# Kernel optimization log

Measured on AMD Instinct MI355X. Metric: run time of the kernel, lower is better.

The kernel has to match this reference:

```python
import math
import jax
import jax.numpy as jnp
from jax import lax
import numpy as np

D_MODEL = 1024
BATCH = 4
SEQ = 4096
DEPTH = 4

N_META = 16
NORM_EPS = 1e-6
CHUNK = 128
CONV_K = 4
N_BRANCH = 4

RWKV_WIDTH = D_MODEL
RWKV_HEAD = 64
RWKV_HEADS = RWKV_WIDTH // RWKV_HEAD
RWKV_W_RANK = 64
RWKV_A_RANK = 64
RWKV_G_RANK = 128
RWKV_V_RANK = 32
RWKV_LN_EPS = 64e-5

SSM_WIDTH = D_MODEL
SSM_HEAD = 64
SSM_HEADS = SSM_WIDTH // SSM_HEAD
SSM_GROUPS = 4
SSM_STATE = 128

RET_HEADS = 8
RET_QK_WIDTH = D_MODEL // 2
RET_V_WIDTH = D_MODEL
RET_QK_HEAD = RET_QK_WIDTH // RET_HEADS
RET_V_HEAD = RET_V_WIDTH // RET_HEADS
ROPE_BASE = 10000.0

LRU_WIDTH = D_MODEL
LRU_BLOCKS = 8
LRU_BLOCK = LRU_WIDTH // LRU_BLOCKS
LRU_C = 8.0

FFN_HIDDEN = -(-8 * D_MODEL // (3 * 256)) * 256

RWKV_SIZES = (RWKV_WIDTH, RWKV_WIDTH, RWKV_WIDTH, RWKV_W_RANK, RWKV_A_RANK, RWKV_G_RANK)
SSM_XBC = SSM_WIDTH + 2 * SSM_GROUPS * SSM_STATE
SSM_SIZES = (SSM_WIDTH, SSM_XBC, SSM_HEADS)
RET_SIZES = (RET_QK_WIDTH, RET_QK_WIDTH, RET_V_WIDTH, RET_V_WIDTH)
LRU_SIZES = (LRU_WIDTH, LRU_WIDTH)
GROUP_SIZES = (sum(RWKV_SIZES), sum(SSM_SIZES), sum(RET_SIZES), sum(LRU_SIZES), N_BRANCH * D_MODEL)
IN_WIDTH = sum(GROUP_SIZES)


def _split(p, sizes):
    return jnp.split(p, np.cumsum(sizes)[:-1].tolist(), axis=-1)


def rms_norm(x, w, eps=NORM_EPS):
    x32 = x.astype(jnp.float32)
    y = x32 * lax.rsqrt(jnp.mean(x32 * x32, axis=-1, keepdims=True) + eps)
    return (y * w.astype(jnp.float32)).astype(x.dtype)


def causal_conv(x, w, b):
    y = lax.conv_general_dilated(x, w[:, None, :].astype(x.dtype), window_strides=(1,),
                                 padding=[(CONV_K - 1, 0)], dimension_numbers=('NWC', 'WIO', 'NWC'),
                                 feature_group_count=x.shape[-1])
    return y + b


def token_shift(p):
    return jnp.pad(p, ((0, 0), (1, 0), (0, 0)))[:, :-1]


def pad_front(t, n):
    return jnp.pad(t, ((0, 0), (n, 0)) + ((0, 0),) * (t.ndim - 2))


def segsum(a):
    n = a.shape[-1]
    cs = jnp.cumsum(a, axis=-1)
    diff = cs[..., :, None] - cs[..., None, :]
    return jnp.where(jnp.tril(jnp.ones((n, n), bool)), diff, -jnp.inf)


def rope(x, pos):
    half = x.shape[-1] // 2
    freq = jnp.power(ROPE_BASE, -jnp.arange(half, dtype=jnp.float32) / half)
    ang = pos[:, None] * freq[None, :]
    cos, sin = jnp.cos(ang)[None, :, None, :], jnp.sin(ang)[None, :, None, :]
    x1, x2 = x[..., :half], x[..., half:]
    return jnp.concatenate([x1 * cos - x2 * sin, x2 * cos + x1 * sin], axis=-1)


def rwkv7_mix(p, mu, w2, a2, g2, vec, r_k, v_first, vres):
    p = p.astype(jnp.float32)
    bsz, t_len, _ = p.shape
    p = p + (token_shift(p) - p) * mu
    r, k, v, wd, ad, gd = _split(p, RWKV_SIZES)
    w0, a0, k_k, k_a, ln_w, ln_b = vec
    w_log = -jax.nn.softplus(-(w0 + jnp.tanh(wd) @ w2)) - 0.5
    decay = jnp.exp(-jnp.exp(w_log))
    a = jax.nn.sigmoid(a0 + ad @ a2)
    g = jax.nn.sigmoid(gd) @ g2
    v_own = v
    if vres is not None:
        v0, v1, v2 = vres
        v = v + (v_first - v) * jax.nn.sigmoid(v0 + (v @ v1) @ v2)

    def hd(t):
        return t.reshape(bsz, t_len, RWKV_HEADS, RWKV_HEAD)

    kk = hd(k * k_k)
    kk = kk / jnp.maximum(jnp.sqrt(jnp.sum(kk * kk, axis=-1, keepdims=True)), 1e-12)
    k = k * (1.0 + (a - 1.0) * k_a)
    r4, w4, k4, v4, a4 = hd(r), hd(decay), hd(k), hd(v), hd(a)

    def step(s, inp):
        r_t, w_t, k_t, v_t, a_t, b_t = inp
        sa = jnp.einsum('bhvk,bhk->bhv', s, a_t)
        s = s * w_t[:, :, None, :] + sa[..., None] * b_t[:, :, None, :] + v_t[..., None] * k_t[:, :, None, :]
        return s, jnp.einsum('bhvk,bhk->bhv', s, r_t)

    s0 = jnp.zeros((bsz, RWKV_HEADS, RWKV_HEAD, RWKV_HEAD), jnp.float32)
    xs = tuple(jnp.moveaxis(t, 1, 0) for t in (r4, w4, k4, v4, -kk, kk * a4))
    _, y = lax.scan(step, s0, xs)
    y = jnp.moveaxis(y, 0, 1)
    mean = jnp.mean(y, axis=-1, keepdims=True)
    var = jnp.mean(jnp.square(y - mean), axis=-1, keepdims=True)
    y = ((y - mean) * lax.rsqrt(var + RWKV_LN_EPS)).reshape(bsz, t_len, RWKV_WIDTH) * ln_w + ln_b
    bonus = jnp.sum(r4 * k4 * r_k, axis=-1, keepdims=True) * v4
    return (y + bonus.reshape(bsz, t_len, RWKV_WIDTH)) * g, v_own


def ssd_mix(p, conv_w, conv_b, dt_bias, a_log, d_skip, norm_w):
    p = p.astype(jnp.float32)
    bsz, t_len, _ = p.shape
    G, E, P, N, L = SSM_GROUPS, SSM_HEADS // SSM_GROUPS, SSM_HEAD, SSM_STATE, CHUNK
    z, xbc, dt = _split(p, SSM_SIZES)
    xbc = jax.nn.silu(causal_conv(xbc, conv_w, conv_b))
    xs, bm, cm = _split(xbc, (SSM_WIDTH, G * N, G * N))
    dt = jax.nn.softplus(dt + dt_bias)
    A = -jnp.exp(a_log.astype(jnp.float32))
    pad = (-t_len) % L
    nc = (t_len + pad) // L

    def chunk(t, *tail):
        return pad_front(t, pad).reshape(bsz, nc, L, *tail)

    x6 = chunk(xs, G, E, P)
    dt5 = chunk(dt, G, E)
    bc = chunk(bm, G, N)
    cc = chunk(cm, G, N)
    dA = jnp.transpose(dt5 * A.reshape(G, E), (0, 3, 4, 1, 2))
    a_cum = jnp.cumsum(dA, axis=-1)
    lmat = jnp.exp(segsum(dA))
    xdt = x6 * dt5[..., None]
    cb = jnp.einsum('bclgn,bcsgn->bcgls', cc, bc)
    y_diag = jnp.einsum('bcgls,bgecls,bcsgep->bclgep', cb, lmat, xdt)
    decay_states = jnp.exp(a_cum[..., -1:] - a_cum)
    states = jnp.einsum('bclgn,bgecl,bclgep->bcgepn', bc, decay_states, xdt)
    states = jnp.concatenate([jnp.zeros_like(states[:, :1]), states], axis=1)
    chunk_decay = jnp.exp(segsum(jnp.pad(a_cum[..., -1], ((0, 0), (0, 0), (0, 0), (1, 0)))))
    states = jnp.einsum('bgezc,bcgepn->bzgepn', chunk_decay, states)[:, :-1]
    y_off = jnp.einsum('bclgn,bcgepn,bgecl->bclgep', cc, states, jnp.exp(a_cum))
    y = y_diag + y_off + x6 * d_skip.reshape(G, E)[..., None]
    y = y.reshape(bsz, nc * L, SSM_WIDTH)[:, pad:] * jax.nn.silu(z)
    yg = y.reshape(bsz, t_len, G, SSM_WIDTH // G)
    yg = yg * lax.rsqrt(jnp.mean(yg * yg, axis=-1, keepdims=True) + 1e-5)
    return yg.reshape(bsz, t_len, SSM_WIDTH) * norm_w


def retention_mix(p):
    p = p.astype(jnp.float32)
    bsz, t_len, _ = p.shape
    H, DK, DV, L = RET_HEADS, RET_QK_HEAD, RET_V_HEAD, CHUNK
    q, k, v, g = _split(p, RET_SIZES)
    pos = jnp.arange(t_len, dtype=jnp.float32)
    q = rope(q.reshape(bsz, t_len, H, DK), pos)
    k = rope(k.reshape(bsz, t_len, H, DK), pos) * (DK ** -0.5)
    v = v.reshape(bsz, t_len, H, DV)
    pad = (-t_len) % L
    nc = (t_len + pad) // L
    qc = pad_front(q, pad).reshape(bsz, nc, L, H, DK)
    kc = pad_front(k, pad).reshape(bsz, nc, L, H, DK)
    vc = pad_front(v, pad).reshape(bsz, nc, L, H, DV)
    log_g = jnp.log1p(-jnp.exp2(-5.0 - jnp.arange(H, dtype=jnp.float32)))
    idx = jnp.arange(L, dtype=jnp.float32)
    rel = idx[:, None] - idx[None, :]
    causal = rel >= 0
    intra = jnp.where(causal, jnp.exp(jnp.where(causal, rel, 0.0)[None] * log_g[:, None, None]), 0.0)
    scores = jnp.einsum('bclhd,bcshd->bchls', qc, kc) * intra
    y_in = jnp.einsum('bchls,bcshe->bclhe', scores, vc)
    k_dec = jnp.exp((L - 1.0 - idx)[None, :] * log_g[:, None])
    q_dec = jnp.exp((idx + 1.0)[None, :] * log_g[:, None])
    chunk_dec = jnp.exp(L * log_g)[None, :, None, None]
    kv = jnp.einsum('bclhd,hl,bclhe->bchde', kc, k_dec, vc)

    def step(r_state, kv_c):
        return chunk_dec * r_state + kv_c, r_state

    _, r_prev = lax.scan(step, jnp.zeros((bsz, H, DK, DV), jnp.float32), jnp.moveaxis(kv, 1, 0))
    y_x = jnp.einsum('bclhd,hl,cbhde->bclhe', qc, q_dec, r_prev)
    y = (y_in + y_x).reshape(bsz, nc * L, H, DV)[:, pad:]
    y = y * lax.rsqrt(jnp.mean(y * y, axis=-1, keepdims=True) + NORM_EPS)
    return jax.nn.silu(g) * y.reshape(bsz, t_len, RET_V_WIDTH)


def rglru_mix(p, conv_w, conv_b, w_gate, b_gate, lam):
    p = p.astype(jnp.float32)
    bsz, t_len, _ = p.shape
    y_in, x_in = _split(p, LRU_SIZES)
    gate = jax.nn.gelu(y_in)
    xc = causal_conv(x_in, conv_w, conv_b)
    xb = xc.reshape(bsz, t_len, LRU_BLOCKS, LRU_BLOCK)
    gates = jnp.einsum('btnc,knce->kbtne', xb, w_gate).reshape(2, bsz, t_len, LRU_WIDTH) + b_gate[:, None, None, :]
    r_gate = jax.nn.sigmoid(gates[0])
    i_gate = jax.nn.sigmoid(gates[1])
    log_a = -LRU_C * r_gate * jax.nn.softplus(-lam)
    a = jnp.exp(log_a)
    u = jnp.sqrt(-jnp.expm1(2.0 * log_a)) * (i_gate * xc)

    def combine(left, right):
        a1, b1 = left
        a2, b2 = right
        return a1 * a2, a2 * b1 + b2

    _, h = lax.associative_scan(combine, (a, u), axis=1)
    return h * gate


def setup_inputs(seed: int = 0) -> dict:
    key = jax.random.key(seed)
    keys = iter(jax.random.split(key, 64))
    f32 = jnp.float32

    def nrm(shape, scale):
        return jax.random.normal(next(keys), shape, f32) * scale

    def uni(shape, lo, hi):
        return jax.random.uniform(next(keys), shape, f32, lo, hi)

    L = DEPTH
    W = RWKV_WIDTH
    dt0 = jnp.exp(uni((L, SSM_HEADS), math.log(1e-3), math.log(1e-1)))
    a_pow = uni((L, LRU_WIDTH), 0.9, 0.999) ** (1.0 / LRU_C)
    rwkv_vec = jnp.stack([uni((L, W), -6.0, -1.0), nrm((L, W), 0.1), 0.85 + nrm((L, W), 0.02),
                          1.0 + nrm((L, W), 0.02), 1.0 + nrm((L, W), 0.02), nrm((L, W), 0.02)], axis=1)
    return {
        "x": nrm((BATCH, SEQ, D_MODEL), 1.0),
        "meta": nrm((N_META, D_MODEL), 1.0),
        "norm_mix": 1.0 + nrm((L, D_MODEL), 0.02),
        "norm_ffn": 1.0 + nrm((L, D_MODEL), 0.02),
# ... rest of the reference not shown
```

## Files before the change

kernel.hip:

```cpp
#include <hip/hip_runtime.h>
#include <hip/hip_cooperative_groups.h>
#include <cstdio>
#include <cstdint>
namespace cg = cooperative_groups;

#define LAS __attribute__((address_space(3)))
typedef unsigned short bf16_t;
typedef short bf16x8 __attribute__((ext_vector_type(8)));
typedef short bf16x4 __attribute__((ext_vector_type(4)));
typedef float f32x4 __attribute__((ext_vector_type(4)));
typedef unsigned u32x4 __attribute__((ext_vector_type(4)));
typedef unsigned u32x2 __attribute__((ext_vector_type(2)));

constexpr int DM = 1024, NB = 4, SEQ = 4096, NMETA = 16, TT = SEQ + NMETA;
constexpr int MMAIN = NB * SEQ;
constexpr int MP = 16640, NTM = MP / 256;
constexpr int INW = 15632, NP = 15872;
constexpr int OFF_SSM = 3328, OFF_RET = 6416, OFF_LRU = 9488, OFF_GATE = 11536, OFF_VLO = 15632;
constexpr int FF = 2816;
constexpr int NLAYER = 4;

constexpr size_t WS_SSQ = 0;
constexpr size_t WS_XBAR = 12u << 20;
constexpr size_t WS_S = 16u << 20;
// ... 354 lines not shown
    { const float* w2g = p.in[6] + (size_t)l * 64 * DM + 64 * h; const float* a2g = p.in[7] + (size_t)l * 64 * DM + 64 * h; const float* g2g = p.in[8] + (size_t)l * 128 * DM + 64 * h;
      for (int idx = tid; idx < 64 * 64; idx += 512) { const int k = idx >> 6, n = idx & 63; W2T[n * 72 + k] = (bf16_t)f2bf(w2g[k * DM + n]); A2T[n * 72 + k] = (bf16_t)f2bf(a2g[k * DM + n]); }
      for (int idx = tid; idx < 128 * 64; idx += 512) { const int k = idx >> 6, n = idx & 63; G2T[n * 136 + k] = (bf16_t)f2bf(g2g[k * DM + n]); }
      if (l >= 1) { const float* v2g = p.in[13] + (size_t)(l - 1) * 32 * DM + 64 * h; for (int idx = tid; idx < 32 * 64; idx += 512) { const int k = idx >> 6, n = idx & 63; V2T[n * 40 + k] = (bf16_t)f2bf(v2g[k * DM + n]); } } }
    if (tid < 192) MU[tid] = mu[(tid >> 6) * 1024 + 64 * h + (tid & 63)];
    if (tid < 64) { W0L[tid] = vec[64 * h + tid]; A0L[tid] = vec[DM + 64 * h + tid]; V0L[tid] = l >= 1 ? v0[64 * h + tid] : 0.f; }
    f32x4 sT[4];
#pragma unroll
    for (int i = 0; i < 4; ++i) sT[i] = (f32x4){0.f, 0.f, 0.f, 0.f};
    int l32 = lane & 31, thalf = lane >> 5; const int hc0 = 64 * h + l32, hc1 = hc0 + 32;
    const float kk_c0 = vec[2 * DM + hc0], ka_c0 = vec[3 * DM + hc0], lnw_c0 = vec[4 * DM + hc0], lnb_c0 = vec[5 * DM + hc0], rk_c0 = rk[hc0];
    const float kk_c1 = vec[2 * DM + hc1], ka_c1 = vec[3 * DM + hc1], lnw_c1 = vec[4 * DM + hc1], lnb_c1 = vec[5 * DM + hc1], rk_c1 = rk[hc1];
    auto trow = [&](int t) -> size_t { return (size_t)row_of(b, t < 0 ? 0 : (t >= TT ? TT - 1 : t)); };
    constexpr int RS = 264;
    const int ra0 = tid, ra1 = tid + 512; const int rr0 = ra0 / 24, pc0 = ra0 % 24, rr1 = ra1 / 24, pc1 = ra1 % 24;
    const int gc0 = (pc0 >> 3) * 1024 + 64 * h + 8 * (pc0 & 7), gc1 = (pc1 >> 3) * 1024 + 64 * h + 8 * (pc1 & 7);
    int xtok[3], xpc[3], xdst[3];
#pragma unroll
    for (int j = 0; j < 3; ++j) { const int xa = tid + 512 * j; xtok[j] = xa / 36; xpc[j] = xa % 36; const int pc = xpc[j], tk = xtok[j];
        xdst[j] = pc < 8 ? 140048 + (tk * 72 + 8 * pc) * 2 : (pc < 16 ? 144656 + (tk * 72 + 8 * (pc - 8)) * 2 : (pc < 32 ? 149264 + (tk * 136 + 8 * (pc - 16)) * 2 : 157968 + (tk * 40 + 8 * (pc - 32)) * 2)); }
    u32x4 pfa0, pfa1, pfv, pfx0, pfx1, pfx2;
#define RWKV_PREFETCH(pn) do { const int t0_ = 32 * (pn) - 1; \
        pfa0 = *(const u32x4*)(P + trow(t0_ + rr0) * NP + gc0); if (t0_ + rr0 < 0) pfa0 = (u32x4){0u, 0u, 0u, 0u}; \
        if (ra1 < 792) pfa1 = *(const u32x4*)(P + trow(t0_ + rr1) * NP + gc1); \
        if (tid < 256) pfv = *(const u32x4*)(VFG + trow(t0_ + 1 + (tid >> 3)) * DM + 64 * h + 8 * (tid & 7)); \
        pfx0 = *(const u32x4*)(XLO + trow(t0_ + 1 + xtok[0]) * XLW + 8 * xpc[0]); pfx1 = *(const u32x4*)(XLO + trow(t0_ + 1 + xtok[1]) * XLW + 8 * xpc[1]); \
        if (tid < 128) pfx2 = *(const u32x4*)(XLO + trow(t0_ + 1 + xtok[2]) * XLW + 8 * xpc[2]); } while (0)
    pfa1 = (u32x4){0u, 0u, 0u, 0u}; pfv = pfa1; pfx2 = pfa1;
    RWKV_PREFETCH(0);
    __syncthreads();
    for (int pp = 0; pp < 129; ++pp) {
        *(LAS u32x4*)(RAW + rr0 * RS + 8 * pc0) = pfa0;
        if (ra1 < 792) *(LAS u32x4*)(RAW + rr1 * RS + 8 * pc1) = pfa1;
        if (tid < 256) *(LAS u32x4*)(RAW + (1 + (tid >> 3)) * RS + 192 + 8 * (tid & 7)) = pfv;
        *(LAS u32x4*)(lds + xdst[0]) = pfx0; *(LAS u32x4*)(lds + xdst[1]) = pfx1; if (tid < 128) *(LAS u32x4*)(lds + xdst[2]) = pfx2;
        if (pp + 1 < 129) RWKV_PREFETCH(pp + 1);
        BAR_LDS();
        RELAUNDER();
        typedef float f32x2 __attribute__((ext_vector_type(2)));
        { unsigned cwv[6], pwv[6]; f32x2 m2v[3];
#pragma unroll
          for (int pj = 0; pj < 6; ++pj) { const int grp = pj % 3, i = 4 * wave + 2 * (pj / 3) + thalf, col = 64 * grp + 2 * l32;
              cwv[pj] = *(const LAS unsigned*)(RAW + (i + 1) * RS + col); pwv[pj] = *(const LAS unsigned*)(RAW + i * RS + col); if (pj < 3) m2v[pj] = *(const LAS f32x2*)(MU + col); }
#pragma unroll
          for (int pj = 0; pj < 6; ++pj) { const int grp = pj % 3, i = 4 * wave + 2 * (pj / 3) + thalf;
              const unsigned cw = cwv[pj], pw = pwv[pj]; const f32x2 m2 = m2v[grp];
              const float c0 = __builtin_bit_cast(float, cw << 16), c1 = __builtin_bit_cast(float, cw & 0xffff0000u), p0 = __builtin_bit_cast(float, pw << 16), p1 = __builtin_bit_cast(float, pw & 0xffff0000u);
              LAS float* dst = grp == 0 ? RM : (grp == 1 ? KM : VM); *(LAS f32x2*)(dst + i * 64 + 2 * l32) = (f32x2){c0 + (p0 - c0) * m2.x, c1 + (p1 - c1) * m2.y}; } }
        RELAUNDER();
        { auto s2_tile = [&](int which, int mt, int nt) { f32x4 acc = (f32x4){0.f, 0.f, 0.f, 0.f};
            if (which == 0) { acc = mma32(ldfrag(XW + 16 * mt * 72, 72, r, q), ldfrag(W2T + nt * 16 * 72, 72, r, q), acc); acc = mma32(ldfrag(XW + 16 * mt * 72 + 32, 72, r, q), ldfrag(W2T + nt * 16 * 72 + 32, 72, r, q), acc); }
            else if (which == 1) { acc = mma32(ldfrag(XA + 16 * mt * 72, 72, r, q), ldfrag(A2T + nt * 16 * 72, 72, r, q), acc); acc = mma32(ldfrag(XA + 16 * mt * 72 + 32, 72, r, q), ldfrag(A2T + nt * 16 * 72 + 32, 72, r, q), acc); }
            else if (which == 2) {
#pragma unroll
                for (int ks = 0; ks < 4; ++ks) acc = mma32(ldfrag(XG + 16 * mt * 136 + 32 * ks, 136, r, q), ldfrag(G2T + nt * 16 * 136 + 32 * ks, 136, r, q), acc); }
            else { acc = mma32(ldfrag(XV + 16 * mt * 40, 40, r, q), ldfrag(V2T + nt * 16 * 40, 40, r, q), acc); }
            const int cc = 16 * nt + r;
#pragma unroll
            for (int j = 0; j < 4; ++j) { const int tok = 16 * mt + 4 * q + j; const float x = acc[j];
                if (which == 0) { const float ex = __expf(-(W0L[cc] + x)); WD[tok * 64 + cc] = __expf(-0.6065306597f * __builtin_amdgcn_rcpf(1.f + ex)); }
                else if (which == 1) AG[tok * 64 + cc] = __builtin_amdgcn_rcpf(1.f + __expf(-(A0L[cc] + x)));
                else if (which == 2) GL[tok * 64 + cc] = x;
                else VG[tok * 64 + cc] = __builtin_amdgcn_rcpf(1.f + __expf(-(V0L[cc] + x))); } };
          if (wave < 4) { const int which = wave >> 1;
#pragma unroll
              for (int mt = 0; mt < 2; ++mt)
#pragma unroll
                  for (int tnt = 0; tnt < 2; ++tnt) s2_tile(which, mt, 2 * (wave & 1) + tnt); }
          else { const int mtg = (wave - 4) >> 1;
#pragma unroll
              for (int tnt = 0; tnt < 2; ++tnt) s2_tile(2, mtg, 2 * (wave & 1) + tnt);
              if (l >= 1) {
#pragma unroll
                  for (int tnt = 0; tnt < 2; ++tnt) s2_tile(3, mtg, 2 * (wave & 1) + tnt); } } }
        BAR_LDS();
        RELAUNDER();
#pragma unroll
        for (int rep = 0; rep < 2; ++rep) { const int tok = 4 * wave + 2 * rep + thalf, e0 = tok * 64 + l32, e1 = e0 + 32;
          const float k0 = KM[e0], k1 = KM[e1], a0 = AG[e0], a1 = AG[e1], vv0 = VM[e0], vv1 = VM[e1], r0 = RM[e0], r1 = RM[e1];
          float kka = k0 * kk_c0, kkb = k1 * kk_c1; float n2 = kka * kka + kkb * kkb;
          const float kp0 = k0 * (1.f + (a0 - 1.f) * ka_c0), kp1 = k1 * (1.f + (a1 - 1.f) * ka_c1);
          float bo = r0 * kp0 * rk_c0 + r1 * kp1 * rk_c1;
          n2 = half_sum32(n2); bo = half_sum32(bo);
          const float inv = rsqrtf(fmaxf(n2, 1e-24f)); kka *= inv; kkb *= inv;
          float vp0 = vv0, vp1 = vv1;
          if (l >= 1) { vp0 = vv0 + (bf2f(RAW[(tok + 1) * RS + 192 + l32]) - vv0) * VG[e0]; vp1 = vv1 + (bf2f(RAW[(tok + 1) * RS + 224 + l32]) - vv1) * VG[e1]; }
          KPp[e0] = kp0; KPp[e1] = kp1; VPp[e0] = vp0; VPp[e1] = vp1; APp[e0] = -kka; APp[e1] = -kkb; BPp[e0] = kka * a0; BPp[e1] = kkb * a1; if (l32 == 0) BON[tok] = bo;
          const int t = 32 * pp + tok;
          if (l == 0 && t < TT) { bf16_t* vf = VFG + (size_t)row_of(b, t) * DM; vf[hc0] = (bf16_t)f2bf(vv0); vf[hc1] = (bf16_t)f2bf(vv1); } }
        BAR_LDS();
        RELAUNDER();
        { const int ch = wave >> 2, i0 = 4 * (wave & 3); LAS unsigned char* ob = lds + REG + ch * OPB;
          LAS bf16_t* AT_ = (LAS bf16_t*)(ob + O_AT); LAS bf16_t* RT_ = (LAS bf16_t*)(ob + O_RT); LAS bf16_t* BTl = (LAS bf16_t*)(ob + O_BT); LAS bf16_t* KTl = (LAS bf16_t*)(ob + O_KT);
          LAS bf16_t* BHt = (LAS bf16_t*)(ob + O_BH); LAS bf16_t* KHt = (LAS bf16_t*)(ob + O_KH); LAS bf16_t* VTt = (LAS bf16_t*)(ob + O_VT);
          float Pv[5]; float run = 1.f;
          const LAS float* wdp = WD + 16 * ch * 64 + lane; float wdv[16], pp[17];
#pragma unroll
          for (int j = 0; j < 16; ++j) wdv[j] = wdp[j * 64];
          pp[0] = 1.f;
#pragma unroll
          for (int j = 0; j < 16; ++j) pp[j + 1] = pp[j] * wdv[j];
          const int sel = wave & 3;
          if (sel == 0) { Pv[0] = pp[0]; Pv[1] = pp[1]; Pv[2] = pp[2]; Pv[3] = pp[3]; Pv[4] = pp[4]; }
          else if (sel == 1) { Pv[0] = pp[4]; Pv[1] = pp[5]; Pv[2] = pp[6]; Pv[3] = pp[7]; Pv[4] = pp[8]; }
          else if (sel == 2) { Pv[0] = pp[8]; Pv[1] = pp[9]; Pv[2] = pp[10]; Pv[3] = pp[11]; Pv[4] = pp[12]; }
          else { Pv[0] = pp[12]; Pv[1] = pp[13]; Pv[2] = pp[14]; Pv[3] = pp[15]; Pv[4] = pp[16]; }
          const float Pall = pp[16]; (void)run;
          float av[4], bv[4], kv[4], rv[4], vv[4];
#pragma unroll
          for (int tt = 0; tt < 4; ++tt) { const int e = (16 * ch + i0 + tt) * 64 + lane; av[tt] = APp[e]; bv[tt] = BPp[e]; kv[tt] = KPp[e]; rv[tt] = RM[e]; vv[tt] = VPp[e]; }
#pragma unroll
          for (int tt = 0; tt < 4; ++tt) { const int i = i0 + tt; const float Pi = Pv[1 + tt], Pp = Pv[tt]; const float ip = __builtin_amdgcn_rcpf(Pi), hp = Pall * ip;
              AT_[i * 72 + lane] = (bf16_t)f2bf(av[tt] * Pp); RT_[i * 72 + lane] = (bf16_t)f2bf(rv[tt] * Pi); BTl[i * 72 + lane] = (bf16_t)f2bf(bv[tt] * ip); KTl[i * 72 + lane] = (bf16_t)f2bf(kv[tt] * ip);
              BHt[lane * TS + i] = (bf16_t)f2bf(bv[tt] * hp); KHt[lane * TS + i] = (bf16_t)f2bf(kv[tt] * hp); VTt[lane * TS + i] = (bf16_t)f2bf(vv[tt]); }
          if ((wave & 3) == 0) PC[ch * 64 + lane] = Pall; }
        BAR_LDS();
        RELAUNDER();
        bf16x4 nrb4, rhs4, v4; f32x4 Y;
#define RWKV_PRE(ch) do { LAS unsigned char* ob = lds + REG + (ch) * OPB; \
            const LAS bf16_t* AT_ = (const LAS bf16_t*)(ob + O_AT); const LAS bf16_t* RT_ = (const LAS bf16_t*)(ob + O_RT); const LAS bf16_t* BTl = (const LAS bf16_t*)(ob + O_BT); const LAS bf16_t* KTl = (const LAS bf16_t*)(ob + O_KT); \
            const LAS bf16_t* VTt = (const LAS bf16_t*)(ob + O_VT); \
            f32x4 mk = (f32x4){0.f, 0.f, 0.f, 0.f}, nb = mk, nk = mk; \
            _Pragma("unroll") for (int ks = 0; ks < 2; ++ks) { const bf16x8 fa = ldfrag(AT_ + 32 * ks, 72, r, q), fr_ = ldfrag(RT_ + 32 * ks, 72, r, q), fb = ldfrag(BTl + 32 * ks, 72, r, q), fk = ldfrag(KTl + 32 * ks, 72, r, q); \
                mk = mma32(fk, fa, mk); nb = mma32(fb, fr_, nb); nk = mma32(fk, fr_, nk); } \
            _Pragma("unroll") for (int j = 0; j < 4; ++j) { const int s_ = 4 * q + j; if (!(s_ < r)) mk[j] = 0.f; if (!(s_ <= r)) { nb[j] = 0.f; nk[j] = 0.f; } } \
            const bf16x4 mak4 = cvt4(mk), nrk4 = cvt4(nk); nrb4 = cvt4(nb); \
            v4 = ldfrag4(VTt + 16 * wave * TS, TS, r, q); \
            bf16x4 sb[4]; \
            _Pragma("unroll") for (int kt = 0; kt < 4; ++kt) sb[kt] = cvt4(sT[kt]); \
            f32x4 RHS = (f32x4){0.f, 0.f, 0.f, 0.f}; Y = RHS; \
            RHS = mma16(mak4, v4, RHS); Y = mma16(nrk4, v4, Y); \
            _Pragma("unroll") for (int kt = 0; kt < 4; ++kt) { RHS = mma16(ldfrag4(AT_ + 16 * kt, 72, r, q), sb[kt], RHS); Y = mma16(ldfrag4(RT_ + 16 * kt, 72, r, q), sb[kt], Y); } \
            rhs4 = cvt4(RHS); } while (0)
#define RWKV_FIN(ch) do { LAS unsigned char* ob = lds + REG + (ch) * OPB; \
            const LAS bf16_t* BHt = (const LAS bf16_t*)(ob + O_BH); const LAS bf16_t* KHt = (const LAS bf16_t*)(ob + O_KH); const LAS bf16_t* TTm = (const LAS bf16_t*)(ob + O_TT); \
            f32x4 U = (f32x4){0.f, 0.f, 0.f, 0.f}; U = mma16(ldfrag4(TTm, 24, r, q), rhs4, U); \
            const bf16x4 ub = cvt4(U); \
            Y = mma16(nrb4, ub, Y); \
            _Pragma("unroll") for (int j = 0; j < 4; ++j) YY[(16 * (ch) + 4 * q + j) * 64 + 16 * wave + r] = Y[j]; \
            _Pragma("unroll") for (int kt = 0; kt < 4; ++kt) { const f32x4 pc4 = *(const LAS f32x4*)(PC + (ch) * 64 + 16 * kt + 4 * q); f32x4 s_ = sT[kt] * pc4; \
// ... 136 lines not shown
        for (int lt = 0; lt < 4; ++lt)
#pragma unroll
            for (int j = 0; j < 4; ++j) { const int ll = 16 * lt + 4 * q + j;
#pragma unroll
                for (int pt = 0; pt < 2; ++pt) { const int pp = 16 * (ptb + pt) + r; YL[ll * 264 + 64 * e + pp] = (bf16_t)f2bf(acc1[lt][pt][j] + De * bf2f(XT[swz72(64 * e + pp, ll >> 3) + (ll & 7)])); } }
        u32x4 zreg[4];
#pragma unroll
        for (int rep = 0; rep < 4; ++rep) { const int idx = tid + 512 * rep, ll = idx >> 5, grp = idx & 31, t = 64 * c - 48 + ll;
            zreg[rep] = *(const u32x4*)(P + (size_t)row_of(b, t >= 0 ? t : 0) * NP + OFF_SSM + 256 * g + 8 * grp); }
        { const float a63 = acu[63], sc = __expf(a63); bf16x8 fx[2][2];
#pragma unroll
          for (int pt = 0; pt < 2; ++pt)
#pragma unroll
              for (int ks = 0; ks < 2; ++ks) { float f[8];
                  const f32x4 ac0 = *(const LAS f32x4*)(acu + 32 * ks + 8 * q), ac1 = *(const LAS f32x4*)(acu + 32 * ks + 8 * q + 4), dt0 = *(const LAS f32x4*)(dtv + 32 * ks + 8 * q), dt1 = *(const LAS f32x4*)(dtv + 32 * ks + 8 * q + 4);
#pragma unroll
                  for (int i = 0; i < 8; ++i) { const float as_ = i < 4 ? ac0[i & 3] : ac1[i & 3], ds_ = i < 4 ? dt0[i & 3] : dt1[i & 3]; f[i] = __expf(a63 - as_) * ds_; }
                  fx[pt][ks] = scale8(*(const LAS bf16x8*)(XT + swz72(64 * e + 16 * (ptb + pt) + r, 4 * ks + q)), f); }
#pragma unroll
          for (int nt = 0; nt < 8; ++nt) { const bf16x8 b0 = *(const LAS bf16x8*)(BT + swz72(16 * nt + r, q)), b1 = *(const LAS bf16x8*)(BT + swz72(16 * nt + r, 4 + q));
#pragma unroll
              for (int pt = 0; pt < 2; ++pt) { f32x4 s_ = st[nt][pt] * sc; s_ = mma32(b0, fx[pt][0], s_); s_ = mma32(b1, fx[pt][1], s_); st[nt][pt] = s_; }
              __builtin_amdgcn_sched_barrier(0); } }
        BAR_LDS();
        RELAUNDER();
#pragma unroll
        for (int rep = 0; rep < 4; ++rep) { const int idx = tid + 512 * rep, ll = idx >> 5, grp = idx & 31, t = 64 * c - 48 + ll; float y[8], zz[8];
            unpack8(*(const LAS u32x4*)(YL + ll * 264 + 8 * grp), y);
            const size_t row = (size_t)row_of(b, t >= 0 ? t : 0);
            unpack8(zreg[rep], zz);
            float ss = 0.f;
#pragma unroll
            for (int k = 0; k < 8; ++k) { y[k] *= siluf_(zz[k]); ss += y[k] * y[k]; }
            ss += __shfl_xor(ss, 1); ss += __shfl_xor(ss, 2); ss += __shfl_xor(ss, 4); ss += __shfl_xor(ss, 8); ss += __shfl_xor(ss, 16);
            const float rs = rsqrtf(ss * (1.f / 256.f) + 1e-5f); const float* nwp = normw + 256 * g + 8 * grp;
            u32x4 w; w.x = pk2(y[0] * rs * nwp[0], y[1] * rs * nwp[1]); w.y = pk2(y[2] * rs * nwp[2], y[3] * rs * nwp[3]); w.z = pk2(y[4] * rs * nwp[4], y[5] * rs * nwp[5]); w.w = pk2(y[6] * rs * nwp[6], y[7] * rs * nwp[7]);
            if (t >= 0) *(u32x4*)(YS1 + row * DM + 256 * g + 8 * grp) = w; }
        BAR_LDS();
    }
}
#undef RELAUNDER
#undef SSD_DT_PREFETCH

__device__ __forceinline__ void ret_unit(const KP& p, int b, int h, LAS unsigned char* lds, const int WAVE_U) {
    int tid_ = TIDX; asm volatile("" : "+v"(tid_)); const int tid = tid_, wave = __builtin_amdgcn_readfirstlane(tid >> 6), lane = tid & 63, r = lane & 15, q = lane >> 4;
    const bf16_t* P = (const bf16_t*)(p.ws + WS_P);
    bf16_t* YS2 = (bf16_t*)(p.ws + WS_YS) + (size_t)2 * MP * DM;
    LAS bf16_t* Q = (LAS bf16_t*)(lds + 0); LAS bf16_t* K = (LAS bf16_t*)(lds + 9216); LAS bf16_t* KT = (LAS bf16_t*)(lds + 18432); LAS bf16_t* VT = (LAS bf16_t*)(lds + 27648);
    LAS bf16_t* CB = (LAS bf16_t*)(lds + 46080); LAS bf16_t* YL = (LAS bf16_t*)(lds + 57344);
    const float lg0 = log2f(1.f - exp2f(-5.f - (float)h));
    f32x4 st[4];
#pragma unroll
    for (int i = 0; i < 4; ++i) st[i] = (f32x4){0.f, 0.f, 0.f, 0.f};
    const int f_ = tid & 31, it = tid >> 5; const float freq = powf(10000.f, -(float)f_ / 32.f);
    float lg = lg0;
    for (int c = 0; c < 65; ++c) {
        asm volatile("" : "+v"(lg));
        u32x4 greg[2];
#pragma unroll
        for (int rep = 0; rep < 2; ++rep) { const int idx = tid + 512 * rep, ll = idx >> 4, grp = idx & 15, t = 64 * c - 48 + ll;
            greg[rep] = *(const u32x4*)(P + (size_t)row_of(b, t >= 0 ? t : 0) * NP + OFF_RET + 2048 + 128 * h + 8 * grp); }
#pragma unroll
        for (int rep = 0; rep < 4; ++rep) { const int i = it + 16 * rep, t = 64 * c - 48 + i; float qa = 0.f, qb = 0.f, ka = 0.f, kb = 0.f;
            { const bf16_t* pr = P + (size_t)row_of(b, t >= 0 ? t : 0) * NP + OFF_RET + 64 * h + f_; const float vz = t >= 0 ? 1.f : 0.f; const float q1 = vz * bf2f(pr[0]), q2 = vz * bf2f(pr[32]), k1 = vz * bf2f(pr[512]), k2 = vz * bf2f(pr[544]);
                double rv = (double)((float)t * freq) * 0.15915494309189535; rv -= __builtin_rint(rv); const float rf = (float)rv; const float sn = __builtin_amdgcn_sinf(rf), cs = __builtin_amdgcn_cosf(rf); qa = q1 * cs - q2 * sn; qb = q2 * cs + q1 * sn; ka = (k1 * cs - k2 * sn) * 0.125f; kb = (k2 * cs + k1 * sn) * 0.125f; }
            Q[i * 72 + f_] = (bf16_t)f2bf(qa); Q[i * 72 + 32 + f_] = (bf16_t)f2bf(qb); const bf16_t kab = (bf16_t)f2bf(ka), kbb = (bf16_t)f2bf(kb);
            K[i * 72 + f_] = kab; K[i * 72 + 32 + f_] = kbb; KT[f_ * 72 + i] = kab; KT[(f_ + 32) * 72 + i] = kbb; }
// ... 82 lines not shown
        { float cw0[8], cw1[8], cw2[8], cw3[8], cb[8]; u32x4 raw[5];
          const int i0 = 2 * tg, t0 = 64 * c - 48 + i0;
#pragma unroll
          for (int j = 0; j < 5; ++j) { const int t = t0 - 3 + j; raw[j] = *(const u32x4*)(P + (size_t)row_of(b, t >= 0 ? t : 0) * NP + pcol); if (t < 0) raw[j] = (u32x4){0u, 0u, 0u, 0u}; }
#pragma unroll
          for (int k = 0; k < 8; ++k) { cw0[k] = conv_w[cb8 + k]; cw1[k] = conv_w[DM + cb8 + k]; cw2[k] = conv_w[2 * DM + cb8 + k]; cw3[k] = conv_w[3 * DM + cb8 + k]; cb[k] = conv_b[cb8 + k]; }
#pragma unroll
          for (int ii = 0; ii < 2; ++ii) { const int t = t0 + ii, i = i0 + ii; float x0[8], x1[8], x2[8], x3[8], o[8];
              unpack8(raw[ii], x0); unpack8(raw[ii + 1], x1); unpack8(raw[ii + 2], x2); unpack8(raw[ii + 3], x3);
#pragma unroll
              for (int k = 0; k < 8; ++k) { const float z = cb[k] + cw0[k] * x0[k] + cw1[k] * x1[k] + cw2[k] * x2[k] + cw3[k] * x3[k]; o[k] = t >= 0 ? z : 0.f; }
              u32x4 w; w.x = pk2(o[0], o[1]); w.y = pk2(o[2], o[3]); w.z = pk2(o[4], o[5]); w.w = pk2(o[6], o[7]);
              *(LAS u32x4*)(XC + i * 136 + 8 * cgp) = w; } }
        BAR_LDS();
        { const int lt = wave & 3;
#pragma unroll
          for (int te = 0; te < 2; ++te) { const int et = 2 * (wave >> 2) + te; f32x4 a0 = (f32x4){0.f, 0.f, 0.f, 0.f}, a1 = a0;
#pragma unroll
              for (int ks = 0; ks < 4; ++ks) { const bf16x8 xa = ldfrag(XC + 16 * lt * 136 + 32 * ks, 136, r, q);
                  a0 = mma32(xa, ldfrag(WGT + (16 * et) * 136 + 32 * ks, 136, r, q), a0); a1 = mma32(xa, ldfrag(WGT + (64 + 16 * et) * 136 + 32 * ks, 136, r, q), a1); }
              const int e = 16 * et + r, chn = 128 * n + 64 * hf + e; const float b0 = bg[chn], b1 = bg[DM + chn], spl = softplusf_(-lam[chn]);
#pragma unroll
              for (int j = 0; j < 4; ++j) { const int tok = 16 * lt + 4 * q + j, t = 64 * c - 48 + tok;
                  const float rg = sigmoidf_(a0[j] + b0), ig = sigmoidf_(a1[j] + b1), la = -8.f * rg * spl; float a = __expf(la), u = __builtin_amdgcn_sqrtf(fmaxf(1.f - __expf(2.f * la), 0.f)) * ig * bf2f(XC[tok * 136 + 64 * hf + e]);
                  if (t < 0) { a = 1.f; u = 0.f; }
                  AA[tok * 64 + e] = a; UU[tok * 64 + e] = u; } } }
        BAR_LDS();
        { const int ch = tid & 63; float A = 1.f, H = 0.f;
#pragma unroll
          for (int i = 0; i < 8; ++i) { const float a = AA[(8 * seg + i) * 64 + ch], u = UU[(8 * seg + i) * 64 + ch]; H = a * H + u; A *= a; }
          SEG[(seg * 64 + ch) * 2] = A; SEG[(seg * 64 + ch) * 2 + 1] = H;
          BAR_LDS();
          float hcar = CAR[ch];
          { float sa[7], sh[7];
#pragma unroll
            for (int s2 = 0; s2 < 7; ++s2) { sa[s2] = SEG[(s2 * 64 + ch) * 2]; sh[s2] = SEG[(s2 * 64 + ch) * 2 + 1]; }
#pragma unroll
            for (int s2 = 0; s2 < 7; ++s2) if (s2 < seg) hcar = sa[s2] * hcar + sh[s2]; }
#pragma unroll
          for (int i = 0; i < 8; ++i) { const int tok = 8 * seg + i, t = 64 * c - 48 + tok; hcar = AA[tok * 64 + ch] * hcar + UU[tok * 64 + ch];
              if (t >= 0) { const size_t row = (size_t)row_of(b, t); const float x = bf2f(yin[i]);
                  const float tu = 0.7978845608f * (x + 0.044715f * x * x * x); const float ge = 0.5f * x * (2.f - 2.f * __builtin_amdgcn_rcpf(1.f + __expf(2.f * tu)));
                  YS3[row * DM + chs] = (bf16_t)f2bf(hcar * ge); } }
          BAR_LDS();
          if (seg == 7) CAR[ch] = hcar; }
        BAR_LDS();
    }
}


__device__ __forceinline__ f32x4 skinny_tile(const bf16_t* A, const bf16_t* Bt, int K, int j, LAS unsigned char* lds, int wave, int lane) {
    const int r = lane & 15, q = lane >> 4; f32x4 acc[4];
#pragma unroll
    for (int nt = 0; nt < 4; ++nt) acc[nt] = (f32x4){0.f, 0.f, 0.f, 0.f};
    const bf16_t* ap = A + (size_t)(MMAIN + r) * K + 8 * q; const bf16_t* bp = Bt + (size_t)(64 * j + r) * K + 8 * q;
    const int nks = K / 32;
    for (int ks = wave; ks < nks; ks += 8) { const bf16x8 a = *(const bf16x8*)(ap + 32 * ks);
#pragma unroll
        for (int nt = 0; nt < 4; ++nt) acc[nt] = mma32(a, *(const bf16x8*)(bp + (size_t)16 * nt * K + 32 * ks), acc[nt]); }
    LAS f32x4* red = (LAS f32x4*)lds;
#pragma unroll
    for (int nt = 0; nt < 4; ++nt) red[(wave * 4 + nt) * 64 + lane] = acc[nt];
    __syncthreads();
    f32x4 tot = (f32x4){0.f, 0.f, 0.f, 0.f};
    if (wave < 4) {
#pragma unroll
        for (int w = 0; w < 8; ++w) tot += red[(w * 4 + wave) * 64 + lane]; }
    __syncthreads();
    return tot;
}
__device__ __forceinline__ void skinny_branch(const bf16_t* YS, const bf16_t* br_t, const bf16_t* P, float* Z, bf16_t* ZB, int j, LAS unsigned char* lds, const int WAVE_U) {
// ... 97 lines not shown
__device__ __forceinline__ void subgrid_barrier(unsigned* word, unsigned nblocks, const int WAVE_U) {
    asm volatile("s_waitcnt vmcnt(0)" ::: "memory");
    __syncthreads();
    if (TIDX == 0) {
        __builtin_amdgcn_fence(__ATOMIC_RELEASE, "agent");
        asm volatile("s_waitcnt vmcnt(0)" ::: "memory");
        (void)xb_add(word, 1u);
        unsigned sp = 0u;
        while (xb_ld(word) < nblocks) { __builtin_amdgcn_s_sleep(1); if (++sp > (1u << 22)) break; }
        __builtin_amdgcn_fence(__ATOMIC_ACQUIRE, "agent");
        asm volatile("s_waitcnt vmcnt(0)" ::: "memory");
    }
    __syncthreads();
}

#ifndef REP_P1
#define REP_P1 1
#endif
#ifndef REP_RWKV
#define REP_RWKV 1
#endif
#ifndef REP_SSD
#define REP_SSD 1
#endif
#ifndef REP_RET
#define REP_RET 1
#endif
#ifndef REP_LRU
#define REP_LRU 1
#endif
#ifndef PH_MASK
#define PH_MASK 1023
#endif
constexpr int LDS_BYTES = 160768;
constexpr int NUNITS = 176;

__global__ void __launch_bounds__(512, 2) fwd_megakernel(KP p) {
    extern __shared__ __attribute__((aligned(16))) unsigned char lds_raw[];
    LAS unsigned char* lds = (LAS unsigned char*)lds_raw;
    cg::grid_group grid = cg::this_grid();
    const int WAVE_U = __builtin_amdgcn_readfirstlane((int)(threadIdx.x >> 6));
    constexpr int G = 256; int bx = blockIdx.x; constexpr int NGW = G * 8;
#define FRESH_TID() int tid_ = TIDX; asm volatile("" : "+v"(tid_)); const int tid = tid_, wave = tid >> 6, lane = tid & 63, gw = bx * 8 + wave; (void)gw; (void)lane
    float* ssq = (float*)(p.ws + WS_SSQ); float* S = (float*)(p.ws + WS_S); bf16_t* HN = (bf16_t*)(p.ws + WS_HN); bf16_t* P = (bf16_t*)(p.ws + WS_P);
    bf16_t* YS = (bf16_t*)(p.ws + WS_YS); float* Z = (float*)(p.ws + WS_Z); bf16_t* ZB = (bf16_t*)(p.ws + WS_ZB); bf16_t* WIN = (bf16_t*)(p.ws + WS_WIN);
    bf16_t* H = (bf16_t*)(p.ws + WS_P);
    {
        FRESH_TID();
        const float* nw0 = p.in[2];
        for (int m = gw; m < MP; m += NGW) {
            const float* src = m < MMAIN ? p.in[0] + (size_t)m * DM : (m < MMAIN + NMETA ? p.in[1] + (size_t)(m - MMAIN) * DM : nullptr);
            float ss = 0.f;
#pragma unroll
            for (int j = 0; j < 4; ++j) { const int col = 4 * lane + 256 * j; f32x4 v = (f32x4){0.f, 0.f, 0.f, 0.f}; if (src) v = *(const f32x4*)(src + col);
                *(f32x4*)(S + (size_t)m * DM + col) = v; const f32x4 w = *(const f32x4*)(nw0 + col);
                u32x2 o; o.x = pk2(v[0] * w[0], v[1] * w[1]); o.y = pk2(v[2] * w[2], v[3] * w[3]); *(u32x2*)(HN + (size_t)m * DM + col) = o;
                ss += (v[0] * v[0] + v[1] * v[1]) + (v[2] * v[2] + v[3] * v[3]); }
#pragma unroll
            for (int o = 1; o < 64; o <<= 1) ss += __shfl_xor(ss, o);
            if (lane < 16) ssq[(size_t)m * 16 + lane] = lane == 0 ? ss : 0.f;
        }
        for (int i = bx * 512 + tid; i < (NP - INW) * DM / 8; i += G * 512) ((u32x4*)(WIN + (size_t)INW * DM))[i] = (u32x4){0u, 0u, 0u, 0u};
        convert_layer(p, 0, lds, gw, NGW, wave, lane);
        if (bx == 0) for (int i = tid; i < XCD_BAR_WORDS + 512; i += 512) ((unsigned*)(p.ws + WS_XBAR))[i] = 0u;
        if (tid == 0) { ((volatile LAS unsigned*)(lds + LDS_BYTES - 16))[0] = 0u; ((volatile LAS unsigned*)(lds + LDS_BYTES - 16))[1] = 0u; }
    }
    grid.sync();
// ... 77 lines not shown
```

Measured before the change: 8.127 ms.

## Relocate RWKV v-first staging to drop a block barrier and trim registers

After: 8.093 ms. No clear change (-0.4%).

```diff
diff --git a/kernel.hip b/kernel.hip
--- a/kernel.hip
+++ b/kernel.hip
@@ -410,7 +410,7 @@
     for (int pp = 0; pp < 129; ++pp) {
         *(LAS u32x4*)(RAW + rr0 * RS + 8 * pc0) = pfa0;
         if (ra1 < 792) *(LAS u32x4*)(RAW + rr1 * RS + 8 * pc1) = pfa1;
-        if (tid < 256) *(LAS u32x4*)(RAW + (1 + (tid >> 3)) * RS + 192 + 8 * (tid & 7)) = pfv;
+        if (tid < 256) { const int tk = tid >> 3; *(LAS u32x4*)(lds + (tk < 24 ? 160528 + tk * 128 : 41728 + (tk - 24) * 128) + 16 * (tid & 7)) = pfv; }
         *(LAS u32x4*)(lds + xdst[0]) = pfx0; *(LAS u32x4*)(lds + xdst[1]) = pfx1; if (tid < 128) *(LAS u32x4*)(lds + xdst[2]) = pfx2;
         if (pp + 1 < 129) RWKV_PREFETCH(pp + 1);
         BAR_LDS();
@@ -462,28 +462,23 @@
           n2 = half_sum32(n2); bo = half_sum32(bo);
           const float inv = rsqrtf(fmaxf(n2, 1e-24f)); kka *= inv; kkb *= inv;
           float vp0 = vv0, vp1 = vv1;
-          if (l >= 1) { vp0 = vv0 + (bf2f(RAW[(tok + 1) * RS + 192 + l32]) - vv0) * VG[e0]; vp1 = vv1 + (bf2f(RAW[(tok + 1) * RS + 224 + l32]) - vv1) * VG[e1]; }
+          if (l >= 1) { const LAS bf16_t* vfp = (const LAS bf16_t*)(lds + (tok < 24 ? 160528 + tok * 128 : 41728 + (tok - 24) * 128)); vp0 = vv0 + (bf2f(vfp[l32]) - vv0) * VG[e0]; vp1 = vv1 + (bf2f(vfp[32 + l32]) - vv1) * VG[e1]; }
           KPp[e0] = kp0; KPp[e1] = kp1; VPp[e0] = vp0; VPp[e1] = vp1; APp[e0] = -kka; APp[e1] = -kkb; BPp[e0] = kka * a0; BPp[e1] = kkb * a1; if (l32 == 0) BON[tok] = bo;
           const int t = 32 * pp + tok;
           if (l == 0 && t < TT) { bf16_t* vf = VFG + (size_t)row_of(b, t) * DM; vf[hc0] = (bf16_t)f2bf(vv0); vf[hc1] = (bf16_t)f2bf(vv1); } }
-        BAR_LDS();
+        LDS_WAIT();
         RELAUNDER();
         { const int ch = wave >> 2, i0 = 4 * (wave & 3); LAS unsigned char* ob = lds + REG + ch * OPB;
           LAS bf16_t* AT_ = (LAS bf16_t*)(ob + O_AT); LAS bf16_t* RT_ = (LAS bf16_t*)(ob + O_RT); LAS bf16_t* BTl = (LAS bf16_t*)(ob + O_BT); LAS bf16_t* KTl = (LAS bf16_t*)(ob + O_KT);
           LAS bf16_t* BHt = (LAS bf16_t*)(ob + O_BH); LAS bf16_t* KHt = (LAS bf16_t*)(ob + O_KH); LAS bf16_t* VTt = (LAS bf16_t*)(ob + O_VT);
           float Pv[5]; float run = 1.f;
-          const LAS float* wdp = WD + 16 * ch * 64 + lane; float wdv[16], pp[17];
-#pragma unroll
-          for (int j = 0; j < 16; ++j) wdv[j] = wdp[j * 64];
-          pp[0] = 1.f;
-#pragma unroll
-          for (int j = 0; j < 16; ++j) pp[j + 1] = pp[j] * wdv[j];
-          const int sel = wave & 3;
-          if (sel == 0) { Pv[0] = pp[0]; Pv[1] = pp[1]; Pv[2] = pp[2]; Pv[3] = pp[3]; Pv[4] = pp[4]; }
-          else if (sel == 1) { Pv[0] = pp[4]; Pv[1] = pp[5]; Pv[2] = pp[6]; Pv[3] = pp[7]; Pv[4] = pp[8]; }
-          else if (sel == 2) { Pv[0] = pp[8]; Pv[1] = pp[9]; Pv[2] = pp[10]; Pv[3] = pp[11]; Pv[4] = pp[12]; }
-          else { Pv[0] = pp[12]; Pv[1] = pp[13]; Pv[2] = pp[14]; Pv[3] = pp[15]; Pv[4] = pp[16]; }
-          const float Pall = pp[16]; (void)run;
+          const LAS float* wdp = WD + 16 * ch * 64 + lane;
+          for (int j = 0; j < i0; ++j) run *= wdp[j * 64];
+          Pv[0] = run;
+#pragma unroll
+          for (int tt = 0; tt < 4; ++tt) { run *= wdp[(i0 + tt) * 64]; Pv[1 + tt] = run; }
+          for (int j = i0 + 4; j < 16; ++j) run *= wdp[j * 64];
+          const float Pall = run;
           float av[4], bv[4], kv[4], rv[4], vv[4];
 #pragma unroll
           for (int tt = 0; tt < 4; ++tt) { const int e = (16 * ch + i0 + tt) * 64 + lane; av[tt] = APp[e]; bv[tt] = BPp[e]; kv[tt] = KPp[e]; rv[tt] = RM[e]; vv[tt] = VPp[e]; }
@@ -686,7 +681,7 @@
             float ss = 0.f;
 #pragma unroll
             for (int k = 0; k < 8; ++k) { y[k] *= siluf_(zz[k]); ss += y[k] * y[k]; }
-            ss += __shfl_xor(ss, 1); ss += __shfl_xor(ss, 2); ss += __shfl_xor(ss, 4); ss += __shfl_xor(ss, 8); ss += __shfl_xor(ss, 16);
+            ss = half_sum32(ss);
             const float rs = rsqrtf(ss * (1.f / 256.f) + 1e-5f); const float* nwp = normw + 256 * g + 8 * grp;
             u32x4 w; w.x = pk2(y[0] * rs * nwp[0], y[1] * rs * nwp[1]); w.y = pk2(y[2] * rs * nwp[2], y[3] * rs * nwp[3]); w.z = pk2(y[4] * rs * nwp[4], y[5] * rs * nwp[5]); w.w = pk2(y[6] * rs * nwp[6], y[7] * rs * nwp[7]);
             if (t >= 0) *(u32x4*)(YS1 + row * DM + 256 * g + 8 * grp) = w; }
@@ -835,11 +830,7 @@
           SEG[(seg * 64 + ch) * 2] = A; SEG[(seg * 64 + ch) * 2 + 1] = H;
           BAR_LDS();
           float hcar = CAR[ch];
-          { float sa[7], sh[7];
-#pragma unroll
-            for (int s2 = 0; s2 < 7; ++s2) { sa[s2] = SEG[(s2 * 64 + ch) * 2]; sh[s2] = SEG[(s2 * 64 + ch) * 2 + 1]; }
-#pragma unroll
-            for (int s2 = 0; s2 < 7; ++s2) if (s2 < seg) hcar = sa[s2] * hcar + sh[s2]; }
+          for (int s2 = 0; s2 < seg; ++s2) hcar = SEG[(s2 * 64 + ch) * 2] * hcar + SEG[(s2 * 64 + ch) * 2 + 1];
 #pragma unroll
           for (int i = 0; i < 8; ++i) { const int tok = 8 * seg + i, t = 64 * c - 48 + tok; hcar = AA[tok * 64 + ch] * hcar + UU[tok * 64 + ch];
               if (t >= 0) { const size_t row = (size_t)row_of(b, t); const float x = bf2f(yin[i]);
@@ -1003,7 +994,7 @@
 #ifndef PH_MASK
 #define PH_MASK 1023
 #endif
-constexpr int LDS_BYTES = 160768;
+constexpr int LDS_BYTES = 163840;
 constexpr int NUNITS = 176;
 
 __global__ void __launch_bounds__(512, 2) fwd_megakernel(KP p) {
```
